# Performance work log

Hardware: AMD Instinct MI355X
Metric: run time of the kernel (lower is better)

The kernel has to match this reference:

```python
"""Hybrid post-norm (DeepNorm) decoder block with parallel gated token mixers.

Inputs:
  x : (BATCH, SEQ, D_MODEL) float32  residual stream input (embedding output)
  p : (DEPTH, BATCH, SEQ, PLE_DIM) float32  per-layer input embeddings
  plus all learned parameters (stacked over DEPTH where per-layer).
Output:
  (BATCH, SEQ, D_MODEL) residual stream after DEPTH layers.

Per layer i:
  z = h @ W_in[i]  (one combined input projection; columns split into
      conv-GLU | q (diff-attn) | k (diff-attn) | v (diff-attn) | branch gates)
  conv branch  : GLU -> causal depthwise conv (width 31) -> LayerNorm -> swish -> proj to D
  attn branch  : causal differential attention with ALiBi, per-head RMSNorm,
                 scaled by (1 - lambda_init) -> proj to D
  merge        : sigmoid(g_conv)*y_conv + sigmoid(g_attn)*y_attn -> W_o
  h = LN1(alpha*h + mix)
  h = LN2(alpha*h + sqrelu_mlp(h) + sigmoid(h @ W_pg) * (p[i] @ W_ple))
"""
import math
import jax, jax.numpy as jnp
from jax import lax

D_MODEL = 1024
BATCH = 4
SEQ = 8192
DEPTH = 1

C_CONV = 512
CONV_WIDTH = 31
N_HEADS = 4
HEAD_DIM = 64
V_DIM = 2 * HEAD_DIM
ATT_WIDTH = N_HEADS * V_DIM
Q_BLOCK = 128
D_FF = 4 * D_MODEL
PLE_DIM = 256
LN_EPS = 1e-5
DEEPNORM_ALPHA = (2.0 * DEPTH) ** 0.25
DEEPNORM_BETA = (8.0 * DEPTH) ** -0.25
N_GLU = 2 * C_CONV
N_QK = N_HEADS * 2 * HEAD_DIM
N_V = ATT_WIDTH
N_GATE = 2 * D_MODEL
SPLITS = (N_GLU, N_GLU + N_QK, N_GLU + 2 * N_QK, N_GLU + 2 * N_QK + N_V, N_GLU + 2 * N_QK + N_V + D_MODEL)
NEG_INF = -1e30


def layer_norm(x, g, b):
    xf = x.astype(jnp.float32)
    mu = jnp.mean(xf, axis=-1, keepdims=True)
    var = jnp.mean(jnp.square(xf - mu), axis=-1, keepdims=True)
    y = (xf - mu) * lax.rsqrt(var + LN_EPS)
    return (y * g.astype(jnp.float32) + b.astype(jnp.float32)).astype(x.dtype)


def rms_norm(x, g):
    xf = x.astype(jnp.float32)
    y = xf * lax.rsqrt(jnp.mean(jnp.square(xf), axis=-1, keepdims=True) + LN_EPS)
    return (y * g.astype(jnp.float32)).astype(x.dtype)


def alibi_slopes():
    return 2.0 ** (-8.0 * jnp.arange(1, N_HEADS + 1, dtype=jnp.float32) / N_HEADS)


def conformer_conv(z, w_dw, ln_g, ln_b, w_pw):
    a, g = jnp.split(z, 2, axis=-1)
    u = a * jax.nn.sigmoid(g)
    u = lax.conv_general_dilated(
        u, w_dw[:, None, :].astype(u.dtype), window_strides=(1,),
        padding=[(CONV_WIDTH - 1, 0)],
        dimension_numbers=("NWC", "WIO", "NWC"),
        feature_group_count=C_CONV)
    u = jax.nn.silu(layer_norm(u, ln_g, ln_b))
    return u @ w_pw


def diff_attention(q, k, v, lam):
    B, S = q.shape[0], q.shape[1]
    nb = S // Q_BLOCK
    scale = HEAD_DIM ** -0.5
    qb = (q * scale).reshape(B, nb, Q_BLOCK, N_HEADS, 2, HEAD_DIM).transpose(1, 0, 3, 4, 2, 5)
    kt = k.transpose(0, 2, 3, 1, 4)
    vt = v.transpose(0, 2, 1, 3)
    slopes = alibi_slopes()
    k_pos = jnp.arange(S)

    def block(args):
        q_blk, blk = args
        q_pos = blk * Q_BLOCK + jnp.arange(Q_BLOCK)
        dist = q_pos[:, None] - k_pos[None, :]
        bias = -slopes[:, None, None] * dist.astype(jnp.float32)
        s = jnp.einsum("bhcqd,bhcsd->bhcqs", q_blk, kt).astype(jnp.float32) + bias[None, :, None]
        s = jnp.where(dist >= 0, s, NEG_INF)
        pr = jax.nn.softmax(s, axis=-1)
        a = pr[:, :, 0] - lam * pr[:, :, 1]
        return jnp.einsum("bhqs,bhsv->bhqv", a.astype(vt.dtype), vt)

    o = lax.map(block, (qb, jnp.arange(nb)))
    return o.transpose(1, 0, 3, 2, 4).reshape(B, S, N_HEADS, V_DIM)


def setup_inputs(seed: int = 0) -> dict:
    key = jax.random.key(seed)
    ks = jax.random.split(key, 32)
    f32 = jnp.float32
    nrm = lambda k, shape, s: jax.random.normal(k, shape, f32) * s
    d_s = D_MODEL ** -0.5
    w_in = jnp.concatenate([
        nrm(ks[2], (DEPTH, D_MODEL, N_GLU + 2 * N_QK), d_s),
        nrm(ks[3], (DEPTH, D_MODEL, N_V), d_s * DEEPNORM_BETA),
        nrm(ks[4], (DEPTH, D_MODEL, N_GATE), d_s),
    ], axis=-1)
    return {
        "x": jax.random.normal(ks[0], (BATCH, SEQ, D_MODEL), f32),
        "p": jax.random.normal(ks[1], (DEPTH, BATCH, SEQ, PLE_DIM), f32),
        "ln0_g": 1.0 + nrm(ks[5], (D_MODEL,), 0.02),
        "ln0_b": nrm(ks[6], (D_MODEL,), 0.02),
        "w_in": w_in,
        "conv_w": nrm(ks[7], (DEPTH, CONV_WIDTH, C_CONV), CONV_WIDTH ** -0.5),
        "conv_ln_g": 1.0 + nrm(ks[8], (DEPTH, C_CONV), 0.02),
        "conv_ln_b": nrm(ks[9], (DEPTH, C_CONV), 0.02),
        "w_conv_out": nrm(ks[10], (DEPTH, C_CONV, D_MODEL), C_CONV ** -0.5 * DEEPNORM_BETA),
        "lambda_q1": nrm(ks[11], (DEPTH, HEAD_DIM), 0.1),
        "lambda_k1": nrm(ks[12], (DEPTH, HEAD_DIM), 0.1),
        "lambda_q2": nrm(ks[13], (DEPTH, HEAD_DIM), 0.1),
        "lambda_k2": nrm(ks[14], (DEPTH, HEAD_DIM), 0.1),
        "subln_g": 1.0 + nrm(ks[15], (DEPTH, ATT_WIDTH), 0.02),
        "w_attn_out": nrm(ks[16], (DEPTH, ATT_WIDTH, D_MODEL), ATT_WIDTH ** -0.5 * DEEPNORM_BETA),
        "w_o": nrm(ks[17], (DEPTH, D_MODEL, D_MODEL), d_s * DEEPNORM_BETA),
        "ln1_g": 1.0 + nrm(ks[18], (DEPTH, D_MODEL), 0.02),
        "ln1_b": nrm(ks[19], (DEPTH, D_MODEL), 0.02),
        "w_ff1": nrm(ks[20], (DEPTH, D_MODEL, D_FF), d_s * DEEPNORM_BETA),
        "w_ff2": nrm(ks[21], (DEPTH, D_FF, D_MODEL), D_FF ** -0.5 * DEEPNORM_BETA),
        "w_ple": nrm(ks[22], (DEPTH, PLE_DIM, D_MODEL), PLE_DIM ** -0.5 * DEEPNORM_BETA),
        "w_ple_gate": nrm(ks[23], (DEPTH, D_MODEL, D_MODEL), d_s),
        "ln2_g": 1.0 + nrm(ks[24], (DEPTH, D_MODEL), 0.02),
        "ln2_b": nrm(ks[25], (DEPTH, D_MODEL), 0.02),
    }


def reference(x, p, ln0_g, ln0_b, w_in, conv_w, conv_ln_g, conv_ln_b, w_conv_out,
              lambda_q1, lambda_k1, lambda_q2, lambda_k2, subln_g, w_attn_out, w_o,
              ln1_g, ln1_b, w_ff1, w_ff2, w_ple, w_ple_gate, ln2_g, ln2_b):
    B, S = x.shape[0], x.shape[1]
    h = layer_norm(x, ln0_g, ln0_b)
    for i in range(DEPTH):
        lambda_init = 0.8 - 0.6 * math.exp(-0.3 * i)
        z = h @ w_in[i]
        z_glu, z_q, z_k, z_v, g_conv, g_attn = jnp.split(z, SPLITS, axis=-1)
        y_conv = conformer_conv(z_glu, conv_w[i], conv_ln_g[i], conv_ln_b[i], w_conv_out[i])
        lam = (jnp.exp(jnp.sum(lambda_q1[i].astype(jnp.float32) * lambda_k1[i].astype(jnp.float32)))
               - jnp.exp(jnp.sum(lambda_q2[i].astype(jnp.float32) * lambda_k2[i].astype(jnp.float32)))
               + lambda_init)
        q = z_q.reshape(B, S, N_HEADS, 2, HEAD_DIM)
        k = z_k.reshape(B, S, N_HEADS, 2, HEAD_DIM)
        v = z_v.reshape(B, S, N_HEADS, V_DIM)
        o = diff_attention(q, k, v, lam)
        o = rms_norm(o, subln_g[i].reshape(N_HEADS, V_DIM)) * (1.0 - lambda_init)
        y_attn = o.reshape(B, S, ATT_WIDTH) @ w_attn_out[i]
        merged = jax.nn.sigmoid(g_conv) * y_conv + jax.nn.sigmoid(g_attn) * y_attn
        h = layer_norm(DEEPNORM_ALPHA * h + merged @ w_o[i], ln1_g[i], ln1_b[i])
        ff = jnp.square(jax.nn.relu(h @ w_ff1[i])) @ w_ff2[i]
        ple = jax.nn.sigmoid(h @ w_ple_gate[i]) * (p[i] @ w_ple[i])
        h = layer_norm(DEEPNORM_ALPHA * h + ff + ple, ln2_g[i], ln2_b[i])
    return h
```

## Files before the change

kernel.hip:

```cpp
#include <hip/hip_runtime.h>
#include <hip/hip_cooperative_groups.h>
#include <cstdio>
#include <cstdint>
namespace cg = cooperative_groups;
namespace pg8 {
#define PG8_LAS __attribute__((address_space(3)))
typedef unsigned short bf16_t;
typedef short bf16x8 __attribute__((ext_vector_type(8)));
typedef float f32x4 __attribute__((ext_vector_type(4)));
typedef unsigned u32x4 __attribute__((ext_vector_type(4)));
constexpr int BM = 256, BK = 64, HALF = 128, HTB = HALF * BK * 2  , STAGE_BYTES = 8 * HTB, NXCD = 8, WGM = 8;

__host__ __device__ __forceinline__ int lds_byte(int r, int c) { const int st = (r >> 4) * 2 + (c >> 5), rr = r & 15, cc = c & 31, ob = rr * 64 + cc * 2; return st * 1024 + (ob ^ (((ob >> 9) & 1) << 5)); }
__host__ __device__ __forceinline__ void stage_rc(int b, int& R, int& C) { const int st = b / 1024, sb = b % 1024, swz = sb ^ (((sb >> 9) & 1) << 5); R = (st >> 1) * 16 + swz / 64; C = (st & 1) * 32 + (swz % 64) / 2; }
__host__ __device__ __forceinline__ int perm32(int rho) { const int n = rho >> 4, i = rho & 15; return 8 * (i >> 2) + 4 * n + (i & 3); }

struct Unit { int pm, pn; };
struct Gemm { const bf16_t* A; const bf16_t* Bt; int M, N, K; };

struct StaticOrder {
    int nM, nN, nwg, G, c;
    __host__ __device__ void init(int M, int N, int G_, int c_) { nM = M / BM; nN = N / BM; nwg = nM * nN; G = G_; c = c_; }
    __host__ __device__ bool next(int i, Unit& u) const {
        const long L = (long)i * G + c; if (L >= nwg) return false;
// ... 114 lines not shown
    PG8_BAR;
    if constexpr (Epi::AFTER_DRAIN) { E.fused(acc, cur, wr, wc, fr, fq, lds, wid, lane); S.done(cur); }
#undef PG8_SA
#undef PG8_SB
#undef PG8_STAGE
#undef PG8_LDA
#undef PG8_LDB
#undef PG8_MMA
#undef PG8_WAIT_V
#undef PG8_WAIT_L
#undef PG8_BAR
#undef PG8_SCHED
}
}
#define LAS __attribute__((address_space(3)))
typedef unsigned short bf16_t;
typedef short bf16x8 __attribute__((ext_vector_type(8)));
typedef short s16x4 __attribute__((ext_vector_type(4)));
typedef float f32x4 __attribute__((ext_vector_type(4)));
typedef float f32x2 __attribute__((ext_vector_type(2)));
typedef float f32x16 __attribute__((ext_vector_type(16)));
typedef unsigned u32x4 __attribute__((ext_vector_type(4)));
typedef unsigned u32x2 __attribute__((ext_vector_type(2)));
typedef __bf16 bf16x2_t __attribute__((ext_vector_type(2)));

constexpr int NWAVES = 8, NTHR = 512;
constexpr int M_ = 32768, SEQ = 8192, DM = 1024, NIN = 4608, DFF = 4096, CCH = 512, PLED = 256, NHEAD = 4;
constexpr int ZQ = 1024, ZK = 1536, ZV = 2048, ZGC = 2560, ZGA = 3584;
constexpr float LOG2E = 1.4426950408889634f;
constexpr float QSCALE = 0.125f * LOG2E;
constexpr float ALPHA = 1.189207115002721f;
constexpr float EPS = 1e-5f;
constexpr float LAMBDA_INIT = 0.2f;
constexpr int LDS_BYTES = 147456;

constexpr size_t MiB = 1u << 20;
constexpr size_t WS_Z = 0;
constexpr size_t WS_WIN = 288 * MiB;
constexpr size_t WS_WFF1 = 297 * MiB;
constexpr size_t WS_WFF2 = 307 * MiB;
constexpr size_t WS_WO = 315 * MiB;
constexpr size_t WS_WC = 317 * MiB;
constexpr size_t WS_WA = 318 * MiB;
constexpr size_t WS_WPLE = 319 * MiB;
constexpr size_t WS_ST0 = 320 * MiB;
constexpr size_t WS_ST1 = 321 * MiB;
constexpr size_t WS_CTL = 320 * MiB + 512 * 1024;
constexpr size_t WS_HB = 322 * MiB;
constexpr size_t WS_PE = 386 * MiB;
constexpr size_t WS_PB = 450 * MiB;
constexpr size_t WS_END = 466 * MiB;

__device__ __forceinline__ unsigned cvtpk(float lo, float hi) { f32x2 v = {lo, hi}; bf16x2_t b = __builtin_convertvector(v, bf16x2_t); return __builtin_bit_cast(unsigned, b); }
__device__ __forceinline__ float bflo(unsigned w) { return __uint_as_float(w << 16); }
__device__ __forceinline__ float bfhi(unsigned w) { return __uint_as_float(w & 0xffff0000u); }
__device__ __forceinline__ float sigm(float x) { return __builtin_amdgcn_rcpf(1.f + __builtin_amdgcn_exp2f(-x * LOG2E)); }
__device__ __forceinline__ float wave_sum(float v) {
#pragma unroll
    for (int o = 1; o < 64; o <<= 1) v += __shfl_xor(v, o);
    return v;
}
__device__ __forceinline__ void unpack8(const u32x4 w, f32x4& a, f32x4& b) {
    a = (f32x4){bflo(w.x), bfhi(w.x), bflo(w.y), bfhi(w.y)}; b = (f32x4){bflo(w.z), bfhi(w.z), bflo(w.w), bfhi(w.w)};
}
__device__ __forceinline__ u32x4 pack8(const f32x4 a, const f32x4 b) {
    u32x4 w; w.x = cvtpk(a[0], a[1]); w.y = cvtpk(a[2], a[3]); w.z = cvtpk(b[0], b[1]); w.w = cvtpk(b[2], b[3]); return w;
}
// ... 118 lines not shown
#pragma unroll
    for (int j = 0; j < 4; ++j) { gv[j] = *((const f32x4*)g + lane + 64 * j); bv[j] = *((const f32x4*)b + lane + 64 * j); }
    for (int row = gw; row < M_; row += ngw) {
        const f32x4* xr = (const f32x4*)(src + (size_t)row * DM) + lane;
        f32x4 v[4]; float s = 0.f;
#pragma unroll
        for (int j = 0; j < 4; ++j) { v[j] = xr[64 * j]; s += (v[j][0] + v[j][1]) + (v[j][2] + v[j][3]); }
        const float mean = wave_sum(s) * (1.f / DM); float s2 = 0.f;
#pragma unroll
        for (int j = 0; j < 4; ++j) { v[j] = v[j] - mean; s2 += (v[j][0] * v[j][0] + v[j][1] * v[j][1]) + (v[j][2] * v[j][2] + v[j][3] * v[j][3]); }
        const float rstd = 1.f / sqrtf(wave_sum(s2) * (1.f / DM) + EPS);
        if (MODE == 0) {
            u32x2* o8 = (u32x2*)(dstb + (size_t)row * DM) + lane;
#pragma unroll
            for (int j = 0; j < 4; ++j) { const f32x4 y = v[j] * rstd * gv[j] + bv[j]; u32x2 w; w.x = cvtpk(y[0], y[1]); w.y = cvtpk(y[2], y[3]); o8[64 * j] = w; }
            if (lane == 0) *(f32x2*)(st + (size_t)row * 2) = (f32x2){mean, rstd};
        } else {
            f32x4* o = (f32x4*)(dstf + (size_t)row * DM) + lane;
#pragma unroll
            for (int j = 0; j < 4; ++j) o[64 * j] = v[j] * rstd * gv[j] + bv[j];
        }
    }
}

__device__ __forceinline__ void conv_unit(LAS unsigned char* lds, const bf16_t* Z, bf16_t* UC, const float* cw, const float* lg, const float* lb, int unit) {
    const int tid = threadIdx.x, lane = tid & 63, wid = tid >> 6;
    const int m0 = unit * 32, s0 = m0 % SEQ;
    float w[31];
#pragma unroll
    for (int k = 0; k < 31; ++k) w[k] = cw[k * CCH + tid];
    float uw[62];
#pragma unroll
    for (int i = 0; i < 62; ++i) {
        float v = 0.f;
        if (s0 - 30 + i >= 0) { const bf16_t* zp = Z + (size_t)(m0 - 30 + i) * NIN + tid; const float a = __uint_as_float((unsigned)zp[0] << 16), gg = __uint_as_float((unsigned)zp[CCH] << 16); v = a * sigm(gg); }
        uw[i] = v;
    }
    LAS float* yl = (LAS float*)lds;
#pragma unroll
    for (int j = 0; j < 32; ++j) { float y = 0.f;
#pragma unroll
        for (int k = 0; k < 31; ++k) y += w[k] * uw[j + k];
        yl[j * CCH + tid] = y; }
    __syncthreads();
#pragma unroll
    for (int rr = 0; rr < 4; ++rr) { const int row = wid * 4 + rr;
        f32x4 v[2]; float s = 0.f;
#pragma unroll
        for (int i = 0; i < 2; ++i) { v[i] = *(const LAS f32x4*)(yl + row * CCH + lane * 4 + 256 * i); s += (v[i][0] + v[i][1]) + (v[i][2] + v[i][3]); }
        const float mean = wave_sum(s) * (1.f / CCH); float s2 = 0.f;
#pragma unroll
        for (int i = 0; i < 2; ++i) { v[i] = v[i] - mean; s2 += (v[i][0] * v[i][0] + v[i][1] * v[i][1]) + (v[i][2] * v[i][2] + v[i][3] * v[i][3]); }
        const float rstd = 1.f / sqrtf(wave_sum(s2) * (1.f / CCH) + EPS);
#pragma unroll
        for (int i = 0; i < 2; ++i) { const int col = lane * 4 + 256 * i; const f32x4 gv = *(const f32x4*)(lg + col), bv = *(const f32x4*)(lb + col);
            f32x4 y = v[i] * rstd * gv + bv;
#pragma unroll
            for (int e = 0; e < 4; ++e) y[e] = y[e] * sigm(y[e]);
            u32x2 o; o.x = cvtpk(y[0], y[1]); o.y = cvtpk(y[2], y[3]); *(u32x2*)(UC + (size_t)(m0 + row) * CCH + col) = o; }
    }
    __syncthreads();
}

constexpr int A_KSTR = 144, A_VSTR = 320, A_KB = 64 * A_KSTR, A_VB = 64 * A_VSTR, A_BUF = 2 * A_KB + A_VB, A_SCR = 2 * A_BUF;
__device__ __forceinline__ int crow(int r, int hi) { return (r & 3) + 8 * (r >> 2) + 4 * hi; }
__device__ __forceinline__ s16x4 vtr(const LAS unsigned char* p) { return __builtin_bit_cast(s16x4, __builtin_amdgcn_ds_read_tr16_b64_v4i16((LAS s16x4*)p)); }

__device__ __forceinline__ void attn_unit(LAS unsigned char* lds, const bf16_t* Z, bf16_t* OA, const float* subg, const unsigned* KM, int b, int h, int qb, float lam) {
    const int tid = threadIdx.x, lane = tid & 63, r32 = lane & 31, hi = lane >> 5;
    const int wid = __builtin_amdgcn_readfirstlane(tid >> 6), rg = wid >> 1, c = wid & 1;
    const size_t brow0 = (size_t)b * SEQ;
    const int q0 = qb * 128, qpos = q0 + 32 * rg + r32;
    const float slope2 = __builtin_amdgcn_exp2f(-2.f * (float)(h + 1)) * LOG2E;
    bf16x8 qf[4];
    { const bf16_t* qp = Z + (brow0 + qpos) * NIN + ZQ + h * 128 + c * 64 + hi * 8;
#pragma unroll
      for (int s = 0; s < 4; ++s) qf[s] = *(const bf16x8*)(qp + 16 * s); }
    const int skey = tid >> 4, sch = tid & 15;
    const bf16_t* gsrc = Z + (brow0 + skey) * NIN + h * 128 + sch * 8;
    const int kdst = (sch >> 3) * A_KB + skey * A_KSTR + (sch & 7) * 16, vdst = 2 * A_KB + skey * A_VSTR + sch * 16;
    u32x4 stg[4];
#define A_GLOAD(t) do { const bf16_t* p_ = gsrc + (size_t)(64 * (t)) * NIN; stg[0] = *(const u32x4*)(p_ + ZK); stg[1] = *(const u32x4*)(p_ + ZK + 32 * NIN); \
        stg[2] = *(const u32x4*)(p_ + ZV); stg[3] = *(const u32x4*)(p_ + ZV + 32 * NIN); } while (0)
#define A_LWRITE(bufo) do { LAS unsigned char* d_ = lds + (bufo); *(LAS u32x4*)(d_ + kdst) = stg[0]; *(LAS u32x4*)(d_ + kdst + 32 * A_KSTR) = stg[1]; \
        *(LAS u32x4*)(d_ + vdst) = stg[2]; *(LAS u32x4*)(d_ + vdst + 32 * A_VSTR) = stg[3]; } while (0)
    const int nt = 2 * (qb + 1);
    LAS float* wscr = (LAS float*)(lds + A_SCR) + wid * 32;
    const int koff = c * A_KB + r32 * A_KSTR + hi * 16;
    const int voff = 2 * A_KB + (4 * hi + ((lane & 15) >> 2)) * A_VSTR + (16 * ((lane >> 4) & 1) + 4 * (lane & 3)) * 2;
    f32x16 O[4];
#pragma unroll
    for (int d = 0; d < 4; ++d)
#pragma unroll
        for (int r = 0; r < 16; ++r) O[d][r] = 0.f;
    float mrun, lrun = 0.f; int t_lo;
    { const bf16_t* kp = Z + (brow0 + qpos) * NIN + ZK + h * 128 + c * 64 + hi * 8;
      float qa = 0.f, qbn = 0.f, dot = 0.f;
#pragma unroll
      for (int s = 0; s < 4; ++s) { const bf16x8 kd = *(const bf16x8*)(kp + 16 * s);
#pragma unroll
          for (int e = 0; e < 8; ++e) { const float qv = __uint_as_float((unsigned)(unsigned short)qf[s][e] << 16), kv = __uint_as_float((unsigned)(unsigned short)kd[e] << 16);
              if (s < 2) qa += qv * qv; else qbn += qv * qv; dot += qv * kv; } }
      qa += __shfl_xor(qa, 32); qbn += __shfl_xor(qbn, 32); dot += __shfl_xor(dot, 32);
      const unsigned* km = KM + ((b * 4 + h) * 2 + c) * 2;
      const float kma = sqrtf(__uint_as_float(km[0])), kmb = sqrtf(__uint_as_float(km[1]));
      const float bnum = (sqrtf(qa) * kma + sqrtf(qbn) * kmb) * 1.01f - dot + 40.f;
      float kmin = (float)qpos - bnum / slope2;
#pragma unroll
      for (int o = 1; o < 64; o <<= 1) kmin = fminf(kmin, __shfl_xor(kmin, o));
      if (lane == 0) ((LAS float*)(lds + A_SCR + 1024))[wid] = kmin;
      mrun = dot; }
    A_GLOAD(nt - 1); A_LWRITE(0); __syncthreads();
    { float kmin = ((LAS float*)(lds + A_SCR + 1024))[0];
#pragma unroll
      for (int w = 1; w < 8; ++w) kmin = fminf(kmin, ((LAS float*)(lds + A_SCR + 1024))[w]);
      t_lo = kmin <= 0.f ? 0 : (int)(kmin * (1.f / 64.f)); if (t_lo > nt - 1) t_lo = nt - 1; t_lo = __builtin_amdgcn_readfirstlane(t_lo); }
    int bufo = 0;
    for (int t = nt - 1; t >= t_lo; --t) {
        if (t > t_lo) A_GLOAD(t - 1);
        const bool skip = (64 * t > q0 + 32 * rg + 31);
        if (!skip) {
            const LAS unsigned char* Kb = lds + bufo + koff;
            const LAS unsigned char* Vb = lds + bufo + voff;
            const float base = slope2 * (float)(64 * t + 4 * hi - qpos) - mrun;
            const float base1 = base + 32.f * slope2;
            f32x16 S0, S1;
#pragma unroll
            for (int r = 0; r < 16; ++r) { const float kr = (float)((r & 3) + 8 * (r >> 2)); S0[r] = __builtin_fmaf(slope2, kr, base); S1[r] = __builtin_fmaf(slope2, kr, base1); }
#pragma unroll
            for (int s = 0; s < 4; ++s) {
                const bf16x8 k0 = *(const LAS bf16x8*)(Kb + s * 32), k1 = *(const LAS bf16x8*)(Kb + 32 * A_KSTR + s * 32);
                S0 = __builtin_amdgcn_mfma_f32_32x32x16_bf16(k0, qf[s], S0, 0, 0, 0);
                S1 = __builtin_amdgcn_mfma_f32_32x32x16_bf16(k1, qf[s], S1, 0, 0, 0);
            }
            if (t >= nt - 2) { const int kb = 64 * (t - (nt - 2)), qrel = 32 * rg + r32;
#pragma unroll
                for (int r = 0; r < 16; ++r) { const int kr = kb + crow(r, hi); if (kr > qrel) S0[r] = -1e30f; if (kr + 32 > qrel) S1[r] = -1e30f; } }
            float rm = fmaxf(S0[0], S1[0]);
#pragma unroll
            for (int r = 1; r < 16; ++r) rm = fmaxf(rm, fmaxf(S0[r], S1[r]));
            rm = fmaxf(rm, __shfl_xor(rm, 32));
            const bool need = rm > 8.f;
            if (__any(need)) {
                const float dl = need ? rm : 0.f; const float al = __builtin_amdgcn_exp2f(-dl);
                lrun *= al; mrun += dl;
                if (hi == 0) wscr[r32] = al;
#pragma unroll
                for (int r = 0; r < 16; ++r) { const float a = wscr[crow(r, hi)]; S0[r] -= dl; S1[r] -= dl;
#pragma unroll
                    for (int d = 0; d < 4; ++d) O[d][r] *= a; }
            }
            float ls = 0.f;
#pragma unroll
            for (int r = 0; r < 16; ++r) { S0[r] = __builtin_amdgcn_exp2f(S0[r]); S1[r] = __builtin_amdgcn_exp2f(S1[r]); ls += S0[r] + S1[r]; }
            lrun += ls;
            bf16x8 pa[4];
            { u32x4 w;
              w.x = cvtpk(S0[0], S0[1]); w.y = cvtpk(S0[2], S0[3]); w.z = cvtpk(S0[4], S0[5]); w.w = cvtpk(S0[6], S0[7]); pa[0] = __builtin_bit_cast(bf16x8, w);
              w.x = cvtpk(S0[8], S0[9]); w.y = cvtpk(S0[10], S0[11]); w.z = cvtpk(S0[12], S0[13]); w.w = cvtpk(S0[14], S0[15]); pa[1] = __builtin_bit_cast(bf16x8, w);
              w.x = cvtpk(S1[0], S1[1]); w.y = cvtpk(S1[2], S1[3]); w.z = cvtpk(S1[4], S1[5]); w.w = cvtpk(S1[6], S1[7]); pa[2] = __builtin_bit_cast(bf16x8, w);
              w.x = cvtpk(S1[8], S1[9]); w.y = cvtpk(S1[10], S1[11]); w.z = cvtpk(S1[12], S1[13]); w.w = cvtpk(S1[14], S1[15]); pa[3] = __builtin_bit_cast(bf16x8, w); }
#pragma unroll
            for (int d = 0; d < 4; ++d)
#pragma unroll
                for (int ks = 0; ks < 4; ++ks) {
                    const s16x4 lo = vtr(Vb + (16 * ks) * A_VSTR + d * 64), hh = vtr(Vb + (16 * ks + 8) * A_VSTR + d * 64);
                    const bf16x8 vf = __builtin_shufflevector(lo, hh, 0, 1, 2, 3, 4, 5, 6, 7);
                    O[d] = __builtin_amdgcn_mfma_f32_32x32x16_bf16(pa[ks], vf, O[d], 0, 0, 0);
                    if (ks == 3) __builtin_amdgcn_sched_barrier(0);
                }
        }
        if (t > t_lo) A_LWRITE(bufo ^ A_BUF);
        __syncthreads();
        bufo ^= A_BUF;
    }
#undef A_GLOAD
#undef A_LWRITE
    lrun += __shfl_xor(lrun, 32);
    { const float f = (c == 0 ? 1.f : -lam) / lrun;
      if (hi == 0) wscr[r32] = f;
#pragma unroll
      for (int r = 0; r < 16; ++r) { const float a = wscr[crow(r, hi)];
#pragma unroll
          for (int d = 0; d < 4; ++d) O[d][r] *= a; } }
    LAS float* xch = (LAS float*)lds + rg * 4096;
    if (c == 1) {
#pragma unroll
        for (int d = 0; d < 4; ++d)
#pragma unroll
            for (int r = 0; r < 16; ++r) xch[(d * 16 + r) * 64 + lane] = O[d][r];
    }
    __syncthreads();
    if (c == 0) {
        float ssq[16];
#pragma unroll
        for (int r = 0; r < 16; ++r) { float s = 0.f;
#pragma unroll
            for (int d = 0; d < 4; ++d) { O[d][r] += xch[(d * 16 + r) * 64 + lane]; s += O[d][r] * O[d][r]; }
            ssq[r] = s; }
#pragma unroll
        for (int o = 1; o < 32; o <<= 1)
#pragma unroll
            for (int r = 0; r < 16; ++r) ssq[r] += __shfl_xor(ssq[r], o);
        float gsc[4];
#pragma unroll
        for (int d = 0; d < 4; ++d) gsc[d] = subg[h * 128 + 32 * d + r32] * (1.f - LAMBDA_INIT);
        bf16_t* ob = OA + (brow0 + q0) * CCH + h * 128;
        const unsigned off0 = (unsigned)((32 * rg + 4 * hi) * CCH + r32);
#pragma unroll
        for (int r = 0; r < 16; ++r) { const float rs = __builtin_amdgcn_rsqf(ssq[r] * (1.f / 128.f) + EPS);
            const unsigned offr = off0 + (unsigned)(((r & 3) + 8 * (r >> 2)) * CCH);
#pragma unroll
            for (int d = 0; d < 4; ++d) ob[offr + 32 * d] = (bf16_t)(cvtpk(O[d][r] * rs * gsc[d], 0.f) & 0xffffu);
            asm volatile("" ::: "memory"); }
    }
    __syncthreads();
}

struct Args {
    const float *x, *p, *ln0g, *ln0b, *w_in, *conv_w, *cln_g, *cln_b, *w_conv_out, *lq1, *lk1, *lq2, *lk2, *subg, *w_attn_out, *w_o,
                *ln1g, *ln1b, *w_ff1, *w_ff2, *w_ple, *w_pg, *ln2g, *ln2b;
    float* out; unsigned char* ws; int ph_lo, ph_hi;
};
constexpr int NPHASE = 9;
#ifndef REP_ATT
#define REP_ATT 1
#endif
#ifndef REP_P1
#define REP_P1 1
#endif
#ifndef REP_CONV
#define REP_CONV 1
#endif
#ifndef REP_P0
#define REP_P0 1
#endif

__global__ void __launch_bounds__(NTHR, 2) fwd_kernel(Args a) {
    extern __shared__ __attribute__((aligned(16))) unsigned char lds_raw[];
    LAS unsigned char* lds = (LAS unsigned char*)lds_raw;
    const int tid = threadIdx.x, lane = tid & 63, wid = __builtin_amdgcn_readfirstlane(tid >> 6);
    const int G = gridDim.x, bx = blockIdx.x;
    const int vcu = (G % 8 == 0) ? (bx % 8) * (G / 8) + bx / 8 : bx;
    const int gw = vcu * NWAVES + wid, ngw = G * NWAVES;
    unsigned char* ws = a.ws;
    bf16_t* Zb = (bf16_t*)(ws + WS_Z); bf16_t* FF1 = (bf16_t*)(ws + WS_Z);
    bf16_t *WIN = (bf16_t*)(ws + WS_WIN), *WFF1 = (bf16_t*)(ws + WS_WFF1), *WFF2 = (bf16_t*)(ws + WS_WFF2), *WO = (bf16_t*)(ws + WS_WO),
           *WC = (bf16_t*)(ws + WS_WC), *WA = (bf16_t*)(ws + WS_WA), *WPLE = (bf16_t*)(ws + WS_WPLE);
    float *ST0 = (float*)(ws + WS_ST0), *ST1 = (float*)(ws + WS_ST1); unsigned* CTL = (unsigned*)(ws + WS_CTL);
    bf16_t *HB = (bf16_t*)(ws + WS_HB), *PE = (bf16_t*)(ws + WS_PE), *PB = (bf16_t*)(ws + WS_PB);
    bf16_t *UC = (bf16_t*)a.out, *OA = (bf16_t*)a.out + (size_t)M_ * CCH;
    const int lo = a.ph_lo, hi = a.ph_hi;
    cg::grid_group grid = cg::this_grid();
#define IN(k) (lo <= (k) && (k) < hi)
#define SEAM(k) do { if (IN(k) && IN((k) + 1)) grid.sync(); } while (0)
// ... 3 lines not shown
        if (bx == 0 && tid < 128) CTL[tid] = 0u;
        constexpr int I_IN = 16 * 144, I_C = 8 * 32, I_A = 8 * 32, I_O = 16 * 32, I_F1 = 16 * 128, I_PG = 16 * 32, I_F2 = 64 * 32, I_PL = 4 * 32;
        constexpr int NIT = I_IN + I_C + I_A + I_O + I_F1 + I_PG + I_F2 + I_PL;
        for (int it = gw; it < NIT; it += ngw) {
            int r = it;
            if (r < I_IN) { transpose_item(a.w_in, DM, NIN, WIN, 0, scr, r, lane); continue; } r -= I_IN;
            if (r < I_C) { transpose_item(a.w_conv_out, CCH, DM, WC, 0, scr, r, lane); continue; } r -= I_C;
            if (r < I_A) { transpose_item(a.w_attn_out, CCH, DM, WA, 0, scr, r, lane); continue; } r -= I_A;
            if (r < I_O) { transpose_item(a.w_o, DM, DM, WO, 0, scr, r, lane); continue; } r -= I_O;
            if (r < I_F1) { transpose_item(a.w_ff1, DM, DFF, WFF1, 0, scr, r, lane); continue; } r -= I_F1;
            if (r < I_PG) { transpose_item(a.w_pg, DM, DM, WFF1, DFF, scr, r, lane); continue; } r -= I_PG;
            if (r < I_F2) { transpose_item(a.w_ff2, DFF, DM, WFF2, 0, scr, r, lane); continue; } r -= I_F2;
            transpose_item(a.w_ple, PLED, DM, WPLE, 0, scr, r, lane);
        }
        ln_rows<0>(a.x, HB, nullptr, ST0, a.ln0g, a.ln0b, gw, ngw, lane);
        for (size_t i = (size_t)(vcu * NTHR + tid); i < (size_t)M_ * PLED / 8; i += (size_t)G * NTHR) {
            const f32x4 v0 = *((const f32x4*)a.p + 2 * i), v1 = *((const f32x4*)a.p + 2 * i + 1);
            *((u32x4*)PB + i) = pack8(v0, v1);
        }
    }
    SEAM(0);
    if (IN(1)) for (int rep = 0; rep < REP_P1; ++rep) {
        { pg8::Gemm g{HB, WIN, M_, NIN, DM}; pg8::StaticOrder S; S.init(M_, NIN, G, bx); EpiZ E{Zb, NIN, 0, CTL + 64};
          pg8::gemm_phase<EpiZ, pg8::StaticOrder, true, true>(lds, g, S, E); }
        { pg8::Gemm g{PB, WPLE, M_, DM, PLED}; pg8::StaticOrder S; S.init(M_, DM, G, bx); EpiZ E{PE, DM, 1, nullptr};
          pg8::gemm_phase<EpiZ, pg8::StaticOrder, true, true>(lds, g, S, E); }
    }
    SEAM(1);
    if (IN(2)) {
        float lam;
        { const float a1 = wave_sum(a.lq1[lane] * a.lk1[lane]), a2 = wave_sum(a.lq2[lane] * a.lk2[lane]); lam = expf(a1) - expf(a2) + LAMBDA_INIT; }
        LAS unsigned* qw = (LAS unsigned*)(lds + A_SCR + 1024 + 64);
        for (;;) {
            if (tid == 0) *qw = atomicAdd(CTL, 1u);
            __syncthreads();
            const int u = (int)*qw;
            __syncthreads();
            if (u >= 1024) break;
            const int qb = 63 - (u >> 4), bh = u & 15; attn_unit(lds, Zb, OA, a.subg, CTL + 64, bh >> 2, bh & 3, qb, lam);
        }
        for (;;) {
            if (tid == 0) *qw = atomicAdd(CTL + 1, 1u);
            __syncthreads();
            const int u = (int)*qw;
            __syncthreads();
            if (u >= 1024) break;
            conv_unit(lds, Zb, UC, a.conv_w, a.cln_g, a.cln_b, u);
        }
    }
    SEAM(2);
    if (IN(3)) {
        { pg8::Gemm g{UC, WC, M_, DM, CCH}; pg8::StaticOrder S; S.init(M_, DM, G, bx); EpiGate E{HB, Zb, ZGC, 0};
          pg8::gemm_phase<EpiGate, pg8::StaticOrder, true, true>(lds, g, S, E); }
        { pg8::Gemm g{OA, WA, M_, DM, CCH}; pg8::StaticOrder S; S.init(M_, DM, G, bx); EpiGate E{HB, Zb, ZGA, 1};
          pg8::gemm_phase<EpiGate, pg8::StaticOrder, true, true>(lds, g, S, E); }
    }
    SEAM(3);
    if (IN(4)) {
        pg8::Gemm g{HB, WO, M_, DM, DM}; pg8::StaticOrder S; S.init(M_, DM, G, bx); EpiRes E{a.x, ST0, a.ln0g, a.ln0b, nullptr, a.out};
        pg8::gemm_phase<EpiRes, pg8::StaticOrder, true, true>(lds, g, S, E);
    }
    SEAM(4);
    if (IN(5)) ln_rows<0>(a.out, HB, nullptr, ST1, a.ln1g, a.ln1b, gw, ngw, lane);
    SEAM(5);
    if (IN(6)) {
        pg8::Gemm g{HB, WFF1, M_, DFF + DM, DM}; pg8::StaticOrder S; S.init(M_, DFF + DM, G, bx); EpiFF1 E{FF1, PE};
        pg8::gemm_phase<EpiFF1, pg8::StaticOrder, true, true>(lds, g, S, E);
    }
    SEAM(6);
    if (IN(7)) {
        pg8::Gemm g{FF1, WFF2, M_, DM, DFF}; pg8::StaticOrder S; S.init(M_, DM, G, bx); EpiRes E{a.out, ST1, a.ln1g, a.ln1b, PE, a.out};
        pg8::gemm_phase<EpiRes, pg8::StaticOrder, true, true>(lds, g, S, E);
    }
    SEAM(7);
    if (IN(8)) ln_rows<1>(a.out, nullptr, a.out, nullptr, a.ln2g, a.ln2b, gw, ngw, lane);
// ... 1 lines not shown
#undef SEAM
}

#ifndef REP_PHASE
#define REP_PHASE -1
#endif
#ifndef N_LAUNCH_MODE
#define N_LAUNCH_MODE 0
#endif
extern "C" void kernel_launch(void* const* d_in, const int* in_sizes, int n_in, void* d_out, int out_size, void* d_ws, size_t ws_size, hipStream_t stream) {
    static int grid = 0;
    if (grid == 0) {
        int dev = 0, cus = 0, per_cu = 0;
        if (n_in != 24 || out_size != M_ * DM || ws_size < WS_END) { fprintf(stderr, "kernel_launch: unexpected shapes (n_in %d out %d ws %zu)\n", n_in, out_size, ws_size); grid = -1; return; }
        (void)hipGetDevice(&dev); (void)hipDeviceGetAttribute(&cus, hipDeviceAttributeMultiprocessorCount, dev);
        if (hipFuncSetAttribute((const void*)fwd_kernel, hipFuncAttributeMaxDynamicSharedMemorySize, LDS_BYTES) != hipSuccess) { fprintf(stderr, "kernel_launch: hipFuncSetAttribute failed\n"); grid = -1; return; }
        if (hipOccupancyMaxActiveBlocksPerMultiprocessor(&per_cu, (const void*)fwd_kernel, NTHR, LDS_BYTES) != hipSuccess || per_cu < 1) { fprintf(stderr, "kernel_launch: occupancy query says %d\n", per_cu); per_cu = 1; }
        (void)hipGetLastError();
        grid = cus * 1;
        if (per_cu < 1) grid = cus;
    }
    if (grid < 0) return;
    Args a{};
    const float** f = (const float**)&a;
    for (int i = 0; i < 24; ++i) f[i] = (const float*)d_in[i];
    a.out = (float*)d_out; a.ws = (unsigned char*)d_ws;
#if N_LAUNCH_MODE == 0
    a.ph_lo = 0; a.ph_hi = NPHASE;
    void* args[] = {&a};
    hipError_t e = hipLaunchCooperativeKernel((const void*)fwd_kernel, dim3(grid), dim3(NTHR), args, LDS_BYTES, stream);
    if (e != hipSuccess) fprintf(stderr, "cooperative launch failed: %s (grid %d)\n", hipGetErrorString(e), grid);
#else
    for (int ph = 0; ph < NPHASE; ++ph) { a.ph_lo = ph; a.ph_hi = ph + 1; hipLaunchKernelGGL(fwd_kernel, dim3(grid), dim3(NTHR), LDS_BYTES, stream, a);
        if (ph == REP_PHASE) hipLaunchKernelGGL(fwd_kernel, dim3(grid), dim3(NTHR), LDS_BYTES, stream, a); }
#endif
}
```

Before: 1.848 ms.

## Restructure attention K/V loads with direct-to-LDS DMA, multi-buffering and wave-team ping-pong

Replaces the register-staged K/V tile copy in the attention unit with global_load_lds direct DMA into a 3-slot K and 4-slot V ring, using XOR-swizzled unpadded layouts. The load is prefetched two tiles ahead with vmcnt-based waits. The 8 waves are split into two teams that run QK/softmax and PV out of phase, so matrix and softmax work can overlap, and Q fragments are kept in LDS instead of registers to ease register pressure. It also makes the conv prologue loads unconditional with a select, and adds per-replay work counters. The cost is more LDS (a larger allocation), inline asm that depends on the m0 register, and more complex synchronisation.

```diff
diff --git a/kernel.hip b/kernel.hip
--- a/kernel.hip
+++ b/kernel.hip
@@ -170,7 +170,7 @@
 constexpr float ALPHA = 1.189207115002721f;
 constexpr float EPS = 1e-5f;
 constexpr float LAMBDA_INIT = 0.2f;
-constexpr int LDS_BYTES = 147456;
+constexpr int LDS_BYTES = 155648;
 
 constexpr size_t MiB = 1u << 20;
 constexpr size_t WS_Z = 0;
@@ -355,9 +355,10 @@
     float uw[62];
 #pragma unroll
     for (int i = 0; i < 62; ++i) {
-        float v = 0.f;
-        if (s0 - 30 + i >= 0) { const bf16_t* zp = Z + (size_t)(m0 - 30 + i) * NIN + tid; const float a = __uint_as_float((unsigned)zp[0] << 16), gg = __uint_as_float((unsigned)zp[CCH] << 16); v = a * sigm(gg); }
-        uw[i] = v;
+        const bool ok = (s0 - 30 + i >= 0);
+        const bf16_t* zp = Z + (size_t)(ok ? m0 - 30 + i : m0) * NIN + tid;
+        const float a = __uint_as_float((unsigned)zp[0] << 16), gg = __uint_as_float((unsigned)zp[CCH] << 16);
+        uw[i] = ok ? a * sigm(gg) : 0.f;
     }
     LAS float* yl = (LAS float*)lds;
 #pragma unroll
@@ -385,13 +386,17 @@
     __syncthreads();
 }
 
-constexpr int A_KSTR = 144, A_VSTR = 320, A_KB = 64 * A_KSTR, A_VB = 64 * A_VSTR, A_BUF = 2 * A_KB + A_VB, A_SCR = 2 * A_BUF;
+constexpr int A_KSTR = 128, A_VSTR = 256, A_KB = 64 * A_KSTR, A_VB = 64 * A_VSTR, A_KSLOT = 2 * A_KB, A_VBASE3 = 3 * A_KSLOT, A_SCR = A_VBASE3 + 4 * A_VB, A_QF = A_SCR + 2048;
+__device__ __forceinline__ void glds16(const void* gsrc, unsigned lds_dst) { unsigned keep;
+    asm volatile("s_mov_b32 %0, m0\n\ts_mov_b32 m0, %2\n\ts_nop 0\n\tglobal_load_lds_dwordx4 %1, off\n\ts_mov_b32 m0, %0" : "=&s"(keep) : "v"(gsrc), "s"(lds_dst) : "memory"); }
+#define A_WAIT_BAR(N) asm volatile("s_waitcnt vmcnt(" #N ") lgkmcnt(0)\n\ts_barrier" ::: "memory")
+__device__ __forceinline__ float max3f(float a, float b, float c) { float r; asm("v_max3_f32 %0, %1, %2, %3" : "=v"(r) : "v"(a), "v"(b), "v"(c)); return r; }
 __device__ __forceinline__ int crow(int r, int hi) { return (r & 3) + 8 * (r >> 2) + 4 * hi; }
 __device__ __forceinline__ s16x4 vtr(const LAS unsigned char* p) { return __builtin_bit_cast(s16x4, __builtin_amdgcn_ds_read_tr16_b64_v4i16((LAS s16x4*)p)); }
 
 __device__ __forceinline__ void attn_unit(LAS unsigned char* lds, const bf16_t* Z, bf16_t* OA, const float* subg, const unsigned* KM, int b, int h, int qb, float lam) {
     const int tid = threadIdx.x, lane = tid & 63, r32 = lane & 31, hi = lane >> 5;
-    const int wid = __builtin_amdgcn_readfirstlane(tid >> 6), rg = wid >> 1, c = wid & 1;
+    const int wid = __builtin_amdgcn_readfirstlane(tid >> 6), team = wid >> 2, rg = (wid >> 1) & 1 | (team << 1), c = wid & 1;
     const size_t brow0 = (size_t)b * SEQ;
     const int q0 = qb * 128, qpos = q0 + 32 * rg + r32;
     const float slope2 = __builtin_amdgcn_exp2f(-2.f * (float)(h + 1)) * LOG2E;
@@ -399,18 +404,22 @@
     { const bf16_t* qp = Z + (brow0 + qpos) * NIN + ZQ + h * 128 + c * 64 + hi * 8;
 #pragma unroll
       for (int s = 0; s < 4; ++s) qf[s] = *(const bf16x8*)(qp + 16 * s); }
-    const int skey = tid >> 4, sch = tid & 15;
-    const bf16_t* gsrc = Z + (brow0 + skey) * NIN + h * 128 + sch * 8;
-    const int kdst = (sch >> 3) * A_KB + skey * A_KSTR + (sch & 7) * 16, vdst = 2 * A_KB + skey * A_VSTR + sch * 16;
-    u32x4 stg[4];
-#define A_GLOAD(t) do { const bf16_t* p_ = gsrc + (size_t)(64 * (t)) * NIN; stg[0] = *(const u32x4*)(p_ + ZK); stg[1] = *(const u32x4*)(p_ + ZK + 32 * NIN); \
-        stg[2] = *(const u32x4*)(p_ + ZV); stg[3] = *(const u32x4*)(p_ + ZV + 32 * NIN); } while (0)
-#define A_LWRITE(bufo) do { LAS unsigned char* d_ = lds + (bufo); *(LAS u32x4*)(d_ + kdst) = stg[0]; *(LAS u32x4*)(d_ + kdst + 32 * A_KSTR) = stg[1]; \
-        *(LAS u32x4*)(d_ + vdst) = stg[2]; *(LAS u32x4*)(d_ + vdst + 32 * A_VSTR) = stg[3]; } while (0)
+    int ksrc, vsrc0;
+    { const int kk = 8 * wid + (lane >> 3); ksrc = kk * NIN + ZK + h * 128 + (((lane & 7) ^ ((kk >> 1) & 7)) << 3);
+      const int kv = 8 * wid + (lane >> 4); vsrc0 = kv * NIN + ZV + h * 128 + (((lane & 15) ^ (4 * (kv & 3))) << 3); }
+    const bf16_t* zb = Z + brow0 * NIN;
+    const unsigned lds0 = (unsigned)(uintptr_t)lds;
+#define A_DMA(t, ko, vo) do { const bf16_t* p_ = zb + (size_t)(64 * (t)) * NIN; \
+        glds16(p_ + ksrc, (unsigned)__builtin_amdgcn_readfirstlane(lds0 + (ko) + wid * 1024)); \
+        glds16(p_ + ksrc + 64, (unsigned)__builtin_amdgcn_readfirstlane(lds0 + (ko) + A_KB + wid * 1024)); \
+        glds16(p_ + vsrc0, (unsigned)__builtin_amdgcn_readfirstlane(lds0 + (vo) + wid * 2048)); \
+        glds16(p_ + vsrc0 + 4 * NIN, (unsigned)__builtin_amdgcn_readfirstlane(lds0 + (vo) + wid * 2048 + 1024)); } while (0)
     const int nt = 2 * (qb + 1);
     LAS float* wscr = (LAS float*)(lds + A_SCR) + wid * 32;
-    const int koff = c * A_KB + r32 * A_KSTR + hi * 16;
-    const int voff = 2 * A_KB + (4 * hi + ((lane & 15) >> 2)) * A_VSTR + (16 * ((lane >> 4) & 1) + 4 * (lane & 3)) * 2;
+    const int kx = (r32 >> 1) & 7;
+    const int koff = c * A_KB + r32 * A_KSTR + ((hi ^ (kx & 1)) << 4), ksx = kx >> 1;
+    const int vq = (lane & 15) >> 2;
+    const int voff = A_VBASE3 + (4 * hi + vq) * A_VSTR + ((lane >> 4) & 1) * 32 + (lane & 3) * 8;
     f32x16 O[4];
 #pragma unroll
     for (int d = 0; d < 4; ++d)
@@ -433,77 +442,102 @@
       for (int o = 1; o < 64; o <<= 1) kmin = fminf(kmin, __shfl_xor(kmin, o));
       if (lane == 0) ((LAS float*)(lds + A_SCR + 1024))[wid] = kmin;
       mrun = dot; }
-    A_GLOAD(nt - 1); A_LWRITE(0); __syncthreads();
+    int ks_cur = (nt - 1) % 3, vs_cur = (nt - 1) & 3;
+    asm volatile("s_waitcnt vmcnt(0)" ::: "memory");
+    A_DMA(nt - 1, ks_cur * A_KSLOT, A_VBASE3 + vs_cur * A_VB);
+    A_DMA(nt - 2, ((ks_cur + 2) % 3) * A_KSLOT, A_VBASE3 + ((vs_cur + 3) & 3) * A_VB);
+    A_WAIT_BAR(4);
     { float kmin = ((LAS float*)(lds + A_SCR + 1024))[0];
 #pragma unroll
       for (int w = 1; w < 8; ++w) kmin = fminf(kmin, ((LAS float*)(lds + A_SCR + 1024))[w]);
       t_lo = kmin <= 0.f ? 0 : (int)(kmin * (1.f / 64.f)); if (t_lo > nt - 1) t_lo = nt - 1; t_lo = __builtin_amdgcn_readfirstlane(t_lo); }
-    int bufo = 0;
-    for (int t = nt - 1; t >= t_lo; --t) {
-        if (t > t_lo) A_GLOAD(t - 1);
-        const bool skip = (64 * t > q0 + 32 * rg + 31);
-        if (!skip) {
-            const LAS unsigned char* Kb = lds + bufo + koff;
-            const LAS unsigned char* Vb = lds + bufo + voff;
-            const float base = slope2 * (float)(64 * t + 4 * hi - qpos) - mrun;
-            const float base1 = base + 32.f * slope2;
-            f32x16 S0, S1;
-#pragma unroll
-            for (int r = 0; r < 16; ++r) { const float kr = (float)((r & 3) + 8 * (r >> 2)); S0[r] = __builtin_fmaf(slope2, kr, base); S1[r] = __builtin_fmaf(slope2, kr, base1); }
-#pragma unroll
-            for (int s = 0; s < 4; ++s) {
-                const bf16x8 k0 = *(const LAS bf16x8*)(Kb + s * 32), k1 = *(const LAS bf16x8*)(Kb + 32 * A_KSTR + s * 32);
-                S0 = __builtin_amdgcn_mfma_f32_32x32x16_bf16(k0, qf[s], S0, 0, 0, 0);
-                S1 = __builtin_amdgcn_mfma_f32_32x32x16_bf16(k1, qf[s], S1, 0, 0, 0);
-            }
-            if (t >= nt - 2) { const int kb = 64 * (t - (nt - 2)), qrel = 32 * rg + r32;
-#pragma unroll
-                for (int r = 0; r < 16; ++r) { const int kr = kb + crow(r, hi); if (kr > qrel) S0[r] = -1e30f; if (kr + 32 > qrel) S1[r] = -1e30f; } }
-            float rm = fmaxf(S0[0], S1[0]);
-#pragma unroll
-            for (int r = 1; r < 16; ++r) rm = fmaxf(rm, fmaxf(S0[r], S1[r]));
-            rm = fmaxf(rm, __shfl_xor(rm, 32));
-            const bool need = rm > 8.f;
-            if (__any(need)) {
-                const float dl = need ? rm : 0.f; const float al = __builtin_amdgcn_exp2f(-dl);
-                lrun *= al; mrun += dl;
-                if (hi == 0) wscr[r32] = al;
-#pragma unroll
-                for (int r = 0; r < 16; ++r) { const float a = wscr[crow(r, hi)]; S0[r] -= dl; S1[r] -= dl;
-#pragma unroll
-                    for (int d = 0; d < 4; ++d) O[d][r] *= a; }
-            }
-            float ls = 0.f;
-#pragma unroll
-            for (int r = 0; r < 16; ++r) { S0[r] = __builtin_amdgcn_exp2f(S0[r]); S1[r] = __builtin_amdgcn_exp2f(S1[r]); ls += S0[r] + S1[r]; }
-            lrun += ls;
-            bf16x8 pa[4];
-            { u32x4 w;
-              w.x = cvtpk(S0[0], S0[1]); w.y = cvtpk(S0[2], S0[3]); w.z = cvtpk(S0[4], S0[5]); w.w = cvtpk(S0[6], S0[7]); pa[0] = __builtin_bit_cast(bf16x8, w);
-              w.x = cvtpk(S0[8], S0[9]); w.y = cvtpk(S0[10], S0[11]); w.z = cvtpk(S0[12], S0[13]); w.w = cvtpk(S0[14], S0[15]); pa[1] = __builtin_bit_cast(bf16x8, w);
-              w.x = cvtpk(S1[0], S1[1]); w.y = cvtpk(S1[2], S1[3]); w.z = cvtpk(S1[4], S1[5]); w.w = cvtpk(S1[6], S1[7]); pa[2] = __builtin_bit_cast(bf16x8, w);
-              w.x = cvtpk(S1[8], S1[9]); w.y = cvtpk(S1[10], S1[11]); w.z = cvtpk(S1[12], S1[13]); w.w = cvtpk(S1[14], S1[15]); pa[3] = __builtin_bit_cast(bf16x8, w); }
-#pragma unroll
-            for (int d = 0; d < 4; ++d)
-#pragma unroll
-                for (int ks = 0; ks < 4; ++ks) {
-                    const s16x4 lo = vtr(Vb + (16 * ks) * A_VSTR + d * 64), hh = vtr(Vb + (16 * ks + 8) * A_VSTR + d * 64);
-                    const bf16x8 vf = __builtin_shufflevector(lo, hh, 0, 1, 2, 3, 4, 5, 6, 7);
-                    O[d] = __builtin_amdgcn_mfma_f32_32x32x16_bf16(pa[ks], vf, O[d], 0, 0, 0);
-                    if (ks == 3) __builtin_amdgcn_sched_barrier(0);
-                }
-        }
-        if (t > t_lo) A_LWRITE(bufo ^ A_BUF);
-        __syncthreads();
-        bufo ^= A_BUF;
-    }
-#undef A_GLOAD
-#undef A_LWRITE
+    const LAS unsigned char* qfl = lds + A_QF + wid * 4096 + lane * 16;
+#pragma unroll
+    for (int s = 0; s < 4; ++s) *(LAS bf16x8*)(lds + A_QF + wid * 4096 + lane * 16 + s * 1024) = qf[s];
+    const int t_first = (64 * (nt - 1) > q0 + 32 * rg + 31) ? nt - 2 : nt - 1;
+    bf16x8 pa[4];
+#define A_QKSM(t) do { \
+        const LAS unsigned char* Kb = lds + ks_cur * A_KSLOT + koff; \
+        const float base = slope2 * (float)(64 * (t) + 4 * hi - qpos) - mrun, base1 = base + 32.f * slope2; \
+        f32x16 S0, S1; \
+        _Pragma("unroll") for (int r = 0; r < 16; ++r) { const float kr = (float)((r & 3) + 8 * (r >> 2)); S0[r] = __builtin_fmaf(slope2, kr, base); S1[r] = __builtin_fmaf(slope2, kr, base1); } \
+        _Pragma("unroll") for (int sh = 0; sh < 2; ++sh) { bf16x8 k0[2], k1[2], qs[2]; \
+          _Pragma("unroll") for (int s = 0; s < 2; ++s) { k0[s] = *(const LAS bf16x8*)(Kb + (((2 * sh + s) ^ ksx) << 5)); k1[s] = *(const LAS bf16x8*)(Kb + 32 * A_KSTR + (((2 * sh + s) ^ ksx) << 5)); qs[s] = *(const LAS bf16x8*)(qfl + (2 * sh + s) * 1024); } \
+          __builtin_amdgcn_sched_barrier(0); \
+          _Pragma("unroll") for (int s = 0; s < 2; ++s) { \
+              S0 = __builtin_amdgcn_mfma_f32_32x32x16_bf16(k0[s], qs[s], S0, 0, 0, 0); \
+              S1 = __builtin_amdgcn_mfma_f32_32x32x16_bf16(k1[s], qs[s], S1, 0, 0, 0); } \
+          __builtin_amdgcn_sched_barrier(0); } \
+        if ((t) >= nt - 2) { const int kb = 64 * ((t) - (nt - 2)), qrel = 32 * rg + r32; \
+            _Pragma("unroll") for (int r = 0; r < 16; ++r) { const int kr = kb + crow(r, hi); if (kr > qrel) S0[r] = -1e30f; if (kr + 32 > qrel) S1[r] = -1e30f; } } \
+        float rm = max3f(S0[0], S1[0], S0[1]), rm2 = max3f(S1[1], S0[2], S1[2]); \
+        _Pragma("unroll") for (int r = 3; r < 15; r += 2) { rm = max3f(rm, S0[r], S1[r]); rm2 = max3f(rm2, S0[r + 1], S1[r + 1]); } \
+        rm = max3f(rm, S0[15], S1[15]); rm = fmaxf(rm, rm2); \
+        rm = fmaxf(rm, __shfl_xor(rm, 32)); \
+        const bool need = rm > 8.f; \
+        if (__any(need)) { \
+            const float dl = need ? rm : 0.f; const float al = __builtin_amdgcn_exp2f(-dl); \
+            lrun *= al; mrun += dl; \
+            if (hi == 0) wscr[r32] = al; \
+            _Pragma("unroll") for (int r = 0; r < 16; ++r) { const float a_ = wscr[crow(r, hi)]; S0[r] -= dl; S1[r] -= dl; \
+                _Pragma("unroll") for (int d = 0; d < 4; ++d) O[d][r] *= a_; } } \
+        f32x2 ls2 = {0.f, 0.f}; \
+        _Pragma("unroll") for (int r = 0; r < 16; ++r) { S0[r] = __builtin_amdgcn_exp2f(S0[r]); S1[r] = __builtin_amdgcn_exp2f(S1[r]); ls2 += (f32x2){S0[r], S1[r]}; } \
+        lrun += ls2.x + ls2.y; \
+        { u32x4 w; \
+          w.x = cvtpk(S0[0], S0[1]); w.y = cvtpk(S0[2], S0[3]); w.z = cvtpk(S0[4], S0[5]); w.w = cvtpk(S0[6], S0[7]); pa[0] = __builtin_bit_cast(bf16x8, w); \
+          w.x = cvtpk(S0[8], S0[9]); w.y = cvtpk(S0[10], S0[11]); w.z = cvtpk(S0[12], S0[13]); w.w = cvtpk(S0[14], S0[15]); pa[1] = __builtin_bit_cast(bf16x8, w); \
+          w.x = cvtpk(S1[0], S1[1]); w.y = cvtpk(S1[2], S1[3]); w.z = cvtpk(S1[4], S1[5]); w.w = cvtpk(S1[6], S1[7]); pa[2] = __builtin_bit_cast(bf16x8, w); \
+          w.x = cvtpk(S1[8], S1[9]); w.y = cvtpk(S1[10], S1[11]); w.z = cvtpk(S1[12], S1[13]); w.w = cvtpk(S1[14], S1[15]); pa[3] = __builtin_bit_cast(bf16x8, w); } \
+    } while (0)
+#define A_VLD(dst, g) do { _Pragma("unroll") for (int k2 = 0; k2 < 2; ++k2) { const int d_ = 2 * ((g) >> 2) + k2, ks = (g) & 3; dst[2 * k2] = vtr(Vb + (16 * ks) * A_VSTR + ((d_ ^ vq) << 6)); dst[2 * k2 + 1] = vtr(Vb + (16 * ks + 8) * A_VSTR + ((d_ ^ vq) << 6)); } } while (0)
+#define A_VMM(src, g) do { _Pragma("unroll") for (int k2 = 0; k2 < 2; ++k2) { const int d_ = 2 * ((g) >> 2) + k2; \
+        const bf16x8 vf = __builtin_shufflevector(src[2 * k2], src[2 * k2 + 1], 0, 1, 2, 3, 4, 5, 6, 7); \
+        O[d_] = __builtin_amdgcn_mfma_f32_32x32x16_bf16(pa[(g) & 3], vf, O[d_], 0, 0, 0); } } while (0)
+#define A_PV(vslot) do { \
+        const LAS unsigned char* Vb = lds + (vslot) * A_VB + voff; \
+        s16x4 va[4], vb[4]; \
+        A_VLD(va, 0); __builtin_amdgcn_sched_barrier(0); \
+        A_VLD(vb, 1); A_VMM(va, 0); __builtin_amdgcn_sched_barrier(0); \
+        A_VLD(va, 2); A_VMM(vb, 1); __builtin_amdgcn_sched_barrier(0); \
+        A_VLD(vb, 3); A_VMM(va, 2); __builtin_amdgcn_sched_barrier(0); \
+        A_VLD(va, 4); A_VMM(vb, 3); __builtin_amdgcn_sched_barrier(0); \
+        A_VLD(vb, 5); A_VMM(va, 4); __builtin_amdgcn_sched_barrier(0); \
+        A_VLD(va, 6); A_VMM(vb, 5); __builtin_amdgcn_sched_barrier(0); \
+        A_VLD(vb, 7); A_VMM(va, 6); __builtin_amdgcn_sched_barrier(0); \
+        A_VMM(vb, 7); __builtin_amdgcn_sched_barrier(0); \
+    } while (0)
+#define A_ITER_HEAD \
+        const int ks_nxt = (ks_cur == 0) ? 2 : ks_cur - 1, vs_nxt = (vs_cur + 3) & 3, vs_prv = (vs_cur + 1) & 3;     \
+        const bool pf = (t - 2 >= t_lo); \
+        if (pf) A_DMA(t - 2, ((ks_cur + 1) % 3) * A_KSLOT, A_VBASE3 + ((vs_cur + 2) & 3) * A_VB);
+#define A_ITER_TAIL \
+        if (pf) A_WAIT_BAR(4); else A_WAIT_BAR(0);            \
+        ks_cur = ks_nxt; vs_cur = vs_nxt; (void)vs_prv;
+    if (team == 0) {
+        for (int t = nt - 1; t >= t_lo - 1; --t) { A_ITER_HEAD
+            if (t >= t_lo && t <= t_first) { A_QKSM(t); A_PV(vs_cur); }
+            A_ITER_TAIL }
+    } else {
+        for (int t = nt - 1; t >= t_lo - 1; --t) { A_ITER_HEAD
+            if (t + 1 <= t_first) A_PV(vs_prv);
+            if (t >= t_lo && t <= t_first) A_QKSM(t);
+            A_ITER_TAIL }
+    }
+#undef A_ITER_HEAD
+#undef A_ITER_TAIL
+#undef A_DMA
+#undef A_QKSM
+#undef A_PV
+#undef A_VLD
+#undef A_VMM
+    int lane_e = lane; asm volatile("" : "+v"(lane_e));
+    const int r32e = lane_e & 31, hie = lane_e >> 5;
     lrun += __shfl_xor(lrun, 32);
     { const float f = (c == 0 ? 1.f : -lam) / lrun;
-      if (hi == 0) wscr[r32] = f;
-#pragma unroll
-      for (int r = 0; r < 16; ++r) { const float a = wscr[crow(r, hi)];
+      if (hie == 0) wscr[r32e] = f;
+#pragma unroll
+      for (int r = 0; r < 16; ++r) { const float a = wscr[crow(r, hie)];
 #pragma unroll
           for (int d = 0; d < 4; ++d) O[d][r] *= a; } }
     LAS float* xch = (LAS float*)lds + rg * 4096;
@@ -511,7 +545,7 @@
 #pragma unroll
         for (int d = 0; d < 4; ++d)
 #pragma unroll
-            for (int r = 0; r < 16; ++r) xch[(d * 16 + r) * 64 + lane] = O[d][r];
+            for (int r = 0; r < 16; ++r) xch[(d * 16 + r) * 64 + lane_e] = O[d][r];
     }
     __syncthreads();
     if (c == 0) {
@@ -519,7 +553,7 @@
 #pragma unroll
         for (int r = 0; r < 16; ++r) { float s = 0.f;
 #pragma unroll
-            for (int d = 0; d < 4; ++d) { O[d][r] += xch[(d * 16 + r) * 64 + lane]; s += O[d][r] * O[d][r]; }
+            for (int d = 0; d < 4; ++d) { O[d][r] += xch[(d * 16 + r) * 64 + lane_e]; s += O[d][r] * O[d][r]; }
             ssq[r] = s; }
 #pragma unroll
         for (int o = 1; o < 32; o <<= 1)
@@ -527,9 +561,9 @@
             for (int r = 0; r < 16; ++r) ssq[r] += __shfl_xor(ssq[r], o);
         float gsc[4];
 #pragma unroll
-        for (int d = 0; d < 4; ++d) gsc[d] = subg[h * 128 + 32 * d + r32] * (1.f - LAMBDA_INIT);
+        for (int d = 0; d < 4; ++d) gsc[d] = subg[h * 128 + 32 * d + r32e] * (1.f - LAMBDA_INIT);
         bf16_t* ob = OA + (brow0 + q0) * CCH + h * 128;
-        const unsigned off0 = (unsigned)((32 * rg + 4 * hi) * CCH + r32);
+        const unsigned off0 = (unsigned)((32 * rg + 4 * hie) * CCH + r32e);
 #pragma unroll
         for (int r = 0; r < 16; ++r) { const float rs = __builtin_amdgcn_rsqf(ssq[r] * (1.f / 128.f) + EPS);
             const unsigned offr = off0 + (unsigned)(((r & 3) + 8 * (r >> 2)) * CCH);
@@ -543,7 +577,7 @@
 struct Args {
     const float *x, *p, *ln0g, *ln0b, *w_in, *conv_w, *cln_g, *cln_b, *w_conv_out, *lq1, *lk1, *lq2, *lk2, *subg, *w_attn_out, *w_o,
                 *ln1g, *ln1b, *w_ff1, *w_ff2, *w_ple, *w_pg, *ln2g, *ln2b;
-    float* out; unsigned char* ws; int ph_lo, ph_hi;
+    float* out; unsigned char* ws; int ph_lo, ph_hi, rep, pad;
 };
 constexpr int NPHASE = 9;
 #ifndef REP_ATT
@@ -613,7 +647,7 @@
         { const float a1 = wave_sum(a.lq1[lane] * a.lk1[lane]), a2 = wave_sum(a.lq2[lane] * a.lk2[lane]); lam = expf(a1) - expf(a2) + LAMBDA_INIT; }
         LAS unsigned* qw = (LAS unsigned*)(lds + A_SCR + 1024 + 64);
         for (;;) {
-            if (tid == 0) *qw = atomicAdd(CTL, 1u);
+            if (tid == 0) *qw = atomicAdd(CTL + 2 * a.rep, 1u);
             __syncthreads();
             const int u = (int)*qw;
             __syncthreads();
@@ -621,7 +655,7 @@
             const int qb = 63 - (u >> 4), bh = u & 15; attn_unit(lds, Zb, OA, a.subg, CTL + 64, bh >> 2, bh & 3, qb, lam);
         }
         for (;;) {
-            if (tid == 0) *qw = atomicAdd(CTL + 1, 1u);
+            if (tid == 0) *qw = atomicAdd(CTL + 2 * a.rep + 1, 1u);
             __syncthreads();
             const int u = (int)*qw;
             __syncthreads();
@@ -689,6 +723,6 @@
     if (e != hipSuccess) fprintf(stderr, "cooperative launch failed: %s (grid %d)\n", hipGetErrorString(e), grid);
 #else
     for (int ph = 0; ph < NPHASE; ++ph) { a.ph_lo = ph; a.ph_hi = ph + 1; hipLaunchKernelGGL(fwd_kernel, dim3(grid), dim3(NTHR), LDS_BYTES, stream, a);
-        if (ph == REP_PHASE) hipLaunchKernelGGL(fwd_kernel, dim3(grid), dim3(NTHR), LDS_BYTES, stream, a); }
+        if (ph == REP_PHASE) { a.rep = 1; hipLaunchKernelGGL(fwd_kernel, dim3(grid), dim3(NTHR), LDS_BYTES, stream, a); a.rep = 0; } }
 #endif
 }
```

Measured after the change: 1.754 ms. 1.05x faster.
